# Optimization experiments

Hardware: AMD Instinct MI355X
Metric: run time of the kernel (lower is better)

## Reference

```python
import math
import jax
import jax.numpy as jnp
from jax import lax
import numpy as np

D_MODEL = 1024
BATCH = 16
SEQ = 4096
DEPTH = 2

CTX_LEN = 256
GRID_W = 64

SWA_HEADS = 4
SWA_KV_HEADS = 2
SWA_HEAD_DIM = 64
SWA_WINDOW = 128
SWA_BLOCK = 128
DN_HEADS = 4
DN_HEAD_DIM = 64
DN_CONV = 5
DN_CHUNK = 64
RET_HEADS = 4
RET_QK_DIM = 32
RET_V_DIM = 64
RET_CHUNK = 64
MLA_HEADS = 4
MLA_Q_RANK = 256
MLA_KV_RANK = 128
MLA_NOPE_DIM = 64
MLA_ROPE_DIM = 32
MLA_V_DIM = 64
MLA_BLOCK = 128

D_FF = 4 * D_MODEL
ROPE_BASE = 10000.0
NORM_EPS = 1e-6
LN_EPS = 1e-5
DEEPNORM_ALPHA = (2 * DEPTH) ** 0.25
DEEPNORM_BETA = (8 * DEPTH) ** -0.25

SWA_Q = SWA_HEADS * SWA_HEAD_DIM
SWA_KV = SWA_KV_HEADS * SWA_HEAD_DIM
DN_W = DN_HEADS * DN_HEAD_DIM
RET_QK = RET_HEADS * RET_QK_DIM
RET_V = RET_HEADS * RET_V_DIM
MLA_OUT = MLA_HEADS * MLA_V_DIM
MIX_WIDTH = SWA_Q + DN_W + RET_V + MLA_OUT
IN_SPLITS = (SWA_Q, SWA_KV, SWA_KV, 3 * DN_W, DN_W, 4 * DN_HEADS, RET_QK, RET_QK, RET_V, RET_V,
             MLA_Q_RANK, MLA_KV_RANK, MLA_ROPE_DIM)
IN_WIDTH = sum(IN_SPLITS)


F32 = jnp.float32


def layer_norm(x, g, b):
    xf = x.astype(F32)
    mu = jnp.mean(xf, axis=-1, keepdims=True)
    var = jnp.mean(jnp.square(xf - mu), axis=-1, keepdims=True)
    return ((xf - mu) * lax.rsqrt(var + LN_EPS) * g.astype(F32) + b.astype(F32)).astype(x.dtype)


def rms_norm(x, g):
    xf = x.astype(F32)
    return (xf * lax.rsqrt(jnp.mean(xf * xf, axis=-1, keepdims=True) + NORM_EPS) * g.astype(F32)).astype(x.dtype)


def head_layer_norm(o, g):
    b_, t_, h_, d_ = o.shape
    mu = jnp.mean(o, axis=-1, keepdims=True)
    var = jnp.mean(jnp.square(o - mu), axis=-1, keepdims=True)
    return ((o - mu) * lax.rsqrt(var + NORM_EPS)).reshape(b_, t_, h_ * d_) * g.astype(F32)


def l2norm(t):
    return t * lax.rsqrt(jnp.sum(t * t, axis=-1, keepdims=True) + NORM_EPS)


def rope_freqs(dim):
    return ROPE_BASE ** (-jnp.arange(0, dim, 2, dtype=F32) / dim)


def axial_rope(rows, rot_dim):
    row = jnp.broadcast_to(jnp.arange(rows, dtype=F32)[:, None], (rows, GRID_W)).reshape(-1)
    col = jnp.broadcast_to(jnp.arange(GRID_W, dtype=F32)[None, :], (rows, GRID_W)).reshape(-1)
    inv = rope_freqs(rot_dim // 2)
    ang = jnp.concatenate([row[:, None] * inv, col[:, None] * inv], axis=-1)
    return jnp.cos(ang), jnp.sin(ang)


def sequence_rope(n_tok, rot_dim):
    ang = jnp.arange(n_tok, dtype=F32)[:, None] * rope_freqs(rot_dim)
    return jnp.cos(ang), jnp.sin(ang)


def apply_rope(x, cos, sin):
    xf = x.astype(F32)
    x1, x2 = jnp.split(xf, 2, axis=-1)
    c = cos[:, None, :]
    s = sin[:, None, :]
    return jnp.concatenate([x1 * c - x2 * s, x1 * s + x2 * c], axis=-1).astype(x.dtype)


def _flip_t(t):
    return jnp.flip(t, axis=2)


def _split_columns(z):
    idx = np.cumsum(np.array(IN_SPLITS))[:-1].tolist()
    return jnp.split(z, idx, axis=-1)


def short_conv(x, w):
    k_width, ch = w.shape
    pad = k_width // 2
    return lax.conv_general_dilated(x, w[:, None, :].astype(x.dtype), window_strides=(1,),
                                    padding=[(pad, pad)], dimension_numbers=('NWC', 'WIO', 'NWC'),
                                    feature_group_count=ch)


def swa_group(q, k, v, qc, kc, vc, sink, cos, sin, with_ctx_out):
    b_, s_, _ = q.shape
    l_ = kc.shape[1]
    grp = SWA_HEADS // SWA_KV_HEADS
    w_ = SWA_BLOCK
    nb = s_ // w_
    d = SWA_HEAD_DIM
    scale = d ** -0.5
    q = apply_rope(q.reshape(b_, s_, SWA_HEADS, d), cos, sin).reshape(b_, nb, w_, SWA_KV_HEADS, grp, d)
    k = apply_rope(k.reshape(b_, s_, SWA_KV_HEADS, d), cos, sin)
    v = v.reshape(b_, s_, SWA_KV_HEADS, d)
    kc = kc.reshape(b_, l_, SWA_KV_HEADS, d)
    vc = vc.reshape(b_, l_, SWA_KV_HEADS, d)

    def band(t):
        tp = jnp.pad(t, ((0, 0), (w_, w_), (0, 0), (0, 0))).reshape(b_, nb + 2, w_, SWA_KV_HEADS, d)
        return jnp.concatenate([tp[:, :-2], tp[:, 1:-1], tp[:, 2:]], axis=2)

    kb, vb = band(k), band(v)
    qpos = jnp.arange(s_).reshape(nb, w_)
    kpos = (jnp.arange(nb) * w_ - w_)[:, None] + jnp.arange(3 * w_)[None, :]
    rel = kpos[:, None, :] - qpos[:, :, None]
    valid = (jnp.abs(rel) <= SWA_WINDOW) & (kpos >= 0)[:, None, :] & (kpos < s_)[:, None, :]
    sink_hg = sink.astype(F32).reshape(SWA_KV_HEADS, grp)
    s_loc = jnp.where(valid, jnp.einsum('bnqhgd,bnkhd->bhgnqk', q, kb).astype(F32) * scale, -jnp.inf)
    s_ctx = jnp.einsum('bnqhgd,bkhd->bhgnqk', q, kc).astype(F32) * scale
    s_sink = jnp.broadcast_to(sink_hg[None, :, :, None, None, None], s_ctx.shape[:-1] + (1,))
    p = jax.nn.softmax(jnp.concatenate([s_loc, s_ctx, s_sink], axis=-1), axis=-1).astype(v.dtype)
    y = (jnp.einsum('bhgnqk,bnkhd->bnqhgd', p[..., :3 * w_], vb)
         + jnp.einsum('bhgnqk,bkhd->bnqhgd', p[..., 3 * w_:3 * w_ + l_], vc)).reshape(b_, s_, SWA_Q)
    yc = None
    if with_ctx_out:
        qcg = qc.reshape(b_, l_, SWA_KV_HEADS, grp, d)
        sc = jnp.einsum('bqhgd,bkhd->bhgqk', qcg, kc).astype(F32) * scale
        ss = jnp.broadcast_to(sink_hg[None, :, :, None, None], sc.shape[:-1] + (1,))
        pc = jax.nn.softmax(jnp.concatenate([sc, ss], axis=-1), axis=-1).astype(vc.dtype)
        yc = jnp.einsum('bhgqk,bkhd->bqhgd', pc[..., :l_], vc).reshape(b_, l_, SWA_Q)
    return y, yc


def _delta_update(s, w_i, u_i, kt_i, gl_i):
    v_new = u_i - jnp.einsum('bhcd,bhde->bhce', w_i, s)
    s_new = s * jnp.exp(gl_i)[..., None, None] + jnp.einsum('bhcd,bhce->bhde', kt_i, v_new)
    return s_new, v_new


def gated_delta_chunked(q, k, v, log_g, beta, state0):
    b_, h_, t_, dk = k.shape
    dv = v.shape[-1]
    c_ = DN_CHUNK
    n = t_ // c_
    k = k.reshape(b_, h_, n, c_, dk)
    v = v.reshape(b_, h_, n, c_, dv)
    g_cum = jnp.cumsum(log_g.reshape(b_, h_, n, c_), axis=-1)
    beta = beta.reshape(b_, h_, n, c_, 1)
    incl = jnp.tril(jnp.ones((c_, c_), bool))
    strict = jnp.tril(jnp.ones((c_, c_), bool), -1)
    decay = jnp.exp(jnp.where(incl, g_cum[..., :, None] - g_cum[..., None, :], -jnp.inf))
    kb = k * beta
    a_mat = jnp.where(strict, jnp.einsum('bhncd,bhnsd->bhncs', kb, k) * decay, 0.0)
    lhs = a_mat + jnp.eye(c_, dtype=a_mat.dtype)
    rhs = jnp.concatenate([kb * jnp.exp(g_cum)[..., None], v * beta], axis=-1)
    wu = lax.linalg.triangular_solve(lhs, rhs, left_side=True, lower=True)
    w, u = wu[..., :dk], wu[..., dk:]
    g_last = g_cum[..., -1]
    k_tail = k * jnp.exp(g_last[..., None] - g_cum)[..., None]
    chunks = lambda t: jnp.moveaxis(t, 2, 0)
    if q is None:
        def step_state(s, inp):
            s_new, _ = _delta_update(s, *inp)
            return s_new, None
        s_last, _ = lax.scan(step_state, state0, (chunks(w), chunks(u), chunks(k_tail), chunks(g_last)))
        return None, s_last
    q = q.reshape(b_, h_, n, c_, dk)
    qk = jnp.einsum('bhncd,bhnsd->bhncs', q, k) * decay
    q_dec = q * jnp.exp(g_cum)[..., None]

    def step(s, inp):
        w_i, u_i, kt_i, gl_i, qd_i, qk_i = inp
        s_new, v_new = _delta_update(s, w_i, u_i, kt_i, gl_i)
        o_i = jnp.einsum('bhcd,bhde->bhce', qd_i, s) + jnp.einsum('bhcs,bhse->bhce', qk_i, v_new)
        return s_new, o_i

    s_last, o = lax.scan(step, state0, (chunks(w), chunks(u), chunks(k_tail), chunks(g_last),
                                        chunks(q_dec), chunks(qk)))
    return jnp.moveaxis(o, 0, 2).reshape(b_, h_, t_, dv), s_last


def deltanet_group(qkv, z, ab, qkv_c, z_c, ab_c, conv_w, a_log, dt_bias, norm_g, with_ctx_out):
    def prep(qkv_, ab_):
        b_, t_, _ = qkv_.shape
        y = jax.nn.silu(short_conv(qkv_, conv_w)).astype(F32)
        q, k, v = [t.reshape(b_, t_, DN_HEADS, DN_HEAD_DIM).transpose(0, 2, 1, 3) for t in jnp.split(y, 3, axis=-1)]
        q = l2norm(q) * DN_HEAD_DIM ** -0.5
        k = l2norm(k)
        ab_ = ab_.astype(F32).reshape(b_, t_, 2, 2, DN_HEADS)
        log_g = -jnp.exp(a_log.astype(F32)) * jax.nn.softplus(ab_[:, :, :, 0] + dt_bias.astype(F32))
        beta = jax.nn.sigmoid(ab_[:, :, :, 1])
        return q, k, v, log_g.transpose(2, 0, 3, 1), beta.transpose(2, 0, 3, 1)

    def out(o, z_):
        b_, t_, _ = z_.shape
        o = rms_norm(o.transpose(0, 2, 1, 3), norm_g) * jax.nn.silu(z_.astype(F32)).reshape(b_, t_, DN_HEADS, DN_HEAD_DIM)
        return o.reshape(b_, t_, DN_W).astype(z_.dtype)

    qc, kc, vc, lgc, bc = prep(qkv_c, ab_c)
    q, k, v, lg, bt = prep(qkv, ab)
    zero = jnp.zeros((qkv.shape[0], DN_HEADS, DN_HEAD_DIM, DN_HEAD_DIM), F32)
    oc_f, s_f = gated_delta_chunked(qc if with_ctx_out else None, kc, vc, lgc[0], bc[0], zero)
    oc_b, s_b = gated_delta_chunked(_flip_t(qc) if with_ctx_out else None, _flip_t(kc), _flip_t(vc),
                                    _flip_t(lgc[1]), _flip_t(bc[1]), zero)
    o_f, _ = gated_delta_chunked(q, k, v, lg[0], bt[0], s_f)
    o_b, _ = gated_delta_chunked(_flip_t(q), _flip_t(k), _flip_t(v), _flip_t(lg[1]), _flip_t(bt[1]), s_b)
    y = out(o_f + _flip_t(o_b), z)
    yc = out(oc_f + _flip_t(oc_b), z_c) if with_ctx_out else None
    return y, yc

# ... rest of the reference not shown
```

## Files before the change

kernel.hip:

```cpp
#include <hip/hip_runtime.h>
#include <hip/hip_cooperative_groups.h>
#include <cstdio>
namespace cg = cooperative_groups;

#define DI __device__ __forceinline__
typedef unsigned short u16;
typedef unsigned int u32;
using bf16x8 = __attribute__((ext_vector_type(8))) short;
using s16x4 = __attribute__((ext_vector_type(4))) short;
using f32x16 = __attribute__((ext_vector_type(16))) float;
typedef __bf16 bfv2 __attribute__((ext_vector_type(2)));
typedef float flv2 __attribute__((ext_vector_type(2)));
#define MFMA(a, b, c) __builtin_amdgcn_mfma_f32_32x32x16_bf16((a), (b), (c), 0, 0, 0)
#define VHALF ((int)__builtin_amdgcn_readfirstlane((int)(threadIdx.x >> 8)))
#define VTID ((int)(threadIdx.x & 255))
#define VB ((int)(blockIdx.x * 2 + VHALF))
#define VG ((int)(gridDim.x * 2))

constexpr int NB = 16, TT = 4096, LC = 256, DM = 1024, NLAT = NB * TT, NCTX = NB * LC, ROWS = NLAT + NCTX;
constexpr int ZW = 2816, DFF = 4096, NPOS = TT + LC;
constexpr int AP = 1152;
constexpr int WP = 1152;
constexpr int WP2 = 4224;
constexpr int HP = 4224;
constexpr int KVP = 576;
constexpr float LOG2E = 1.4426950408889634f;
constexpr float DN_ALPHA = 1.4142135623730951f;
constexpr int C_AQ = 0, C_AK = 256, C_AV = 384, C_BQKV = 512, C_BZ = 1280, C_BAB = 1536, C_CQ = 1552, C_CK = 1680,
              C_CV = 1808, C_CG = 2064, C_DCQ = 2320, C_DCKV = 2576, C_DKR = 2704;

constexpr size_t al256(size_t x) { return (x + 255) & ~size_t(255); }
constexpr size_t SZ_WIN = (size_t)ZW * WP * 2, SZ_WOUT = (size_t)DM * WP * 2, SZ_WFF = (size_t)DFF * WP * 2,
                 SZ_WUQ = 384 * 256 * 2, SZ_WUKV = 512 * 128 * 2;
constexpr size_t O_WIN = 0;
constexpr size_t O_WOUT = O_WIN + 2 * SZ_WIN;
constexpr size_t O_WFF1 = O_WOUT + 2 * SZ_WOUT;
constexpr size_t O_WFF2 = O_WFF1 + 2 * SZ_WFF;
constexpr size_t O_WUQ = O_WFF2 + 2 * SZ_WFF;
constexpr size_t O_WUKV = O_WUQ + 2 * SZ_WUQ;
constexpr size_t O_MOD = O_WUKV + 2 * SZ_WUKV;
constexpr size_t O_TAB = al256(O_MOD + 2 * 17 * 6144 * 4);
constexpr size_t O_CNT = O_TAB + (size_t)TT * 64 * 8;
constexpr size_t O_GRAW = O_CNT + 256;
constexpr size_t O_G2 = O_GRAW + (size_t)ROWS * 16 * 4;
constexpr size_t O_XC = O_G2 + (size_t)ROWS * 16 * 4;
constexpr size_t O_ACT = O_XC + (size_t)NCTX * DM * 4;
constexpr size_t O_Z = O_ACT + (size_t)ROWS * AP * 2;
constexpr size_t O_QA = O_Z + (size_t)ROWS * ZW * 2;
constexpr size_t O_KA = O_QA + (size_t)NB * 4 * NPOS * 64 * 2;
constexpr size_t O_QD = O_KA + (size_t)NB * 2 * NPOS * 64 * 2;
constexpr size_t O_KVD = O_QD + (size_t)ROWS * 384 * 2;
constexpr size_t O_KR = O_KVD + (size_t)ROWS * KVP * 2;
constexpr size_t O_QKVB = O_KR + (size_t)ROWS * 32 * 2;
constexpr size_t O_OB = O_QKVB + (size_t)ROWS * 768 * 2;
constexpr size_t O_QC = O_OB + (size_t)ROWS * 256 * 2;
constexpr size_t O_KC = O_QC + (size_t)ROWS * 128 * 2;
constexpr size_t WS_END = O_KC + (size_t)ROWS * 128 * 2;
static_assert(O_Z + (size_t)ROWS * HP * 2 <= WS_END, "hid alias");
static_assert((size_t)DM * WP2 * 2 <= SZ_WFF, "ff2 weights");
static_assert(WS_END <= (size_t)1073741824, "workspace");

constexpr int LDS_BYTES = 73728;

struct Params {
  const float *x, *c, *ctx, *c_ctx, *ada_w, *ada_b, *w_in, *swa_sink, *dn_conv_w, *dn_a_log, *dn_dt_bias, *dn_norm_g,
      *ret_l1m, *ret_norm_g, *mla_q_norm, *mla_w_uq, *mla_kv_norm, *mla_w_ukv, *w_out, *ln1_g, *ln1_b, *w_ff1, *w_ff2,
      *ln2_g, *ln2_b;
  float* out;
  unsigned char* ws;
};

DI u16 f2bf(float x) { return __builtin_bit_cast(u16, (__bf16)x); }
DI float bf2f(u16 v) { return __uint_as_float(((u32)v) << 16); }
DI u32 pack2(float a, float b) {
  flv2 f = {a, b};
  bfv2 v = __builtin_convertvector(f, bfv2);
  return __builtin_bit_cast(u32, v);
}
DI float bflo(u32 u) { return __uint_as_float(u << 16); }
DI float bfhi(u32 u) { return __uint_as_float(u & 0xffff0000u); }
DI int crow(int reg, int h) { return (reg & 3) + 8 * (reg >> 2) + 4 * h; }
DI float wave_sum(float v) {
#pragma unroll
  for (int o = 32; o >= 1; o >>= 1) v += __shfl_xor(v, o);
  return v;
}
DI float siluf(float x) { return x / (1.f + __expf(-x)); }
DI f32x16 zero16() {
  f32x16 z;
#pragma unroll
  for (int i = 0; i < 16; ++i) z[i] = 0.f;
  return z;
}

DI void scat8s(u16* base, int stride, const uint4& v, float f) {
  base[0 * stride] = f2bf(bflo(v.x) * f); base[1 * stride] = f2bf(bfhi(v.x) * f);
  base[2 * stride] = f2bf(bflo(v.y) * f); base[3 * stride] = f2bf(bfhi(v.y) * f);
  base[4 * stride] = f2bf(bflo(v.z) * f); base[5 * stride] = f2bf(bfhi(v.z) * f);
  base[6 * stride] = f2bf(bflo(v.w) * f); base[7 * stride] = f2bf(bfhi(v.w) * f);
}
DI void scat8r(u16* base, int stride, const uint4& v) {
  base[0 * stride] = (u16)(v.x & 0xffffu); base[1 * stride] = (u16)(v.x >> 16);
  base[2 * stride] = (u16)(v.y & 0xffffu); base[3 * stride] = (u16)(v.y >> 16);
  base[4 * stride] = (u16)(v.z & 0xffffu); base[5 * stride] = (u16)(v.z >> 16);
  base[6 * stride] = (u16)(v.w & 0xffffu); base[7 * stride] = (u16)(v.w >> 16);
}
DI float sumsq8(const uint4& u) {
  float s = 0.f, a;
  a = bflo(u.x); s += a * a; a = bfhi(u.x); s += a * a;
  a = bflo(u.y); s += a * a; a = bfhi(u.y); s += a * a;
  a = bflo(u.z); s += a * a; a = bfhi(u.z); s += a * a;
  a = bflo(u.w); s += a * a; a = bfhi(u.w); s += a * a;
  return s;
}
typedef u32 u32x4 __attribute__((ext_vector_type(4)));
DI u32x4 ldg16(const u16* p) { return *(const u32x4*)p; }
DI void unpack8(const u32x4& u, float* f) {
  f[0] = bflo(u[0]); f[1] = bfhi(u[0]); f[2] = bflo(u[1]); f[3] = bfhi(u[1]);
  f[4] = bflo(u[2]); f[5] = bfhi(u[2]); f[6] = bflo(u[3]); f[7] = bfhi(u[3]);
}
DI u32x4 pack8(const float* f) {
  u32x4 o;
  o[0] = pack2(f[0], f[1]); o[1] = pack2(f[2], f[3]); o[2] = pack2(f[4], f[5]); o[3] = pack2(f[6], f[7]);
  return o;
}
DI float* xrow(const Params& p, int row) {
  return row < NLAT ? p.out + (size_t)row * DM : (float*)(p.ws + O_XC) + (size_t)(row - NLAT) * DM;
}
DI const float* xrow0(const Params& p, int row) {
  return row < NLAT ? p.x + (size_t)row * DM : p.ctx + (size_t)(row - NLAT) * DM;
}
DI int rowb(int row) { return row < NLAT ? (row >> 12) : 16; }

constexpr int CSL = 132;
constexpr int GS = 72;
template <typename Epi>
DI void gemm_tile(const u16* __restrict__ A, int lda, const u16* __restrict__ Bt, int ldb, int K, char* lds, Epi epi) {
  u16* As = (u16*)lds;
  u16* Bs = As + 256 * GS;
  float* Cs = (float*)lds;
  int tid_ = VTID;
  asm volatile("" : "+v"(tid_));
  const int tid = tid_, wave = tid >> 6, lane = tid & 63, r = lane & 31, h = lane >> 5;
  const int wm = wave >> 1, wn = wave & 1;
  f32x16 acc[4][2];
#pragma unroll
  for (int i = 0; i < 4; ++i)
#pragma unroll
    for (int j = 0; j < 2; ++j) acc[i][j] = zero16();
  const int lrow = tid >> 3, lcol = (tid & 7) * 8;
  const u16* Ap = A + (size_t)lrow * lda + lcol;
  const u16* Bp = Bt + (size_t)lrow * ldb + lcol;
  u16* Aw = As + lrow * GS + lcol;
  u16* Bw = Bs + lrow * GS + lcol;
  u32x4 ra[8], rb[4];
#define GT_LOAD(k0)                                                                 \
  {                                                                                 \
    _Pragma("unroll") for (int i_ = 0; i_ < 8; ++i_) ra[i_] = ldg16(Ap + (size_t)(i_ * 32) * lda + (k0)); \
    _Pragma("unroll") for (int i_ = 0; i_ < 4; ++i_) rb[i_] = ldg16(Bp + (size_t)(i_ * 32) * ldb + (k0)); \
  }
#define GT_STORE()                                                                  \
  {                                                                                 \
    _Pragma("unroll") for (int i_ = 0; i_ < 8; ++i_) *(u32x4*)(Aw + i_ * 32 * GS) = ra[i_]; \
    _Pragma("unroll") for (int i_ = 0; i_ < 4; ++i_) *(u32x4*)(Bw + i_ * 32 * GS) = rb[i_]; \
  }
#define GT_COMPUTE()                                                                              \
  _Pragma("unroll") for (int ks = 0; ks < 4; ++ks) {                                              \
    bf16x8 fa[4], fb[2];                                                                          \
    _Pragma("unroll") for (int i_ = 0; i_ < 4; ++i_)                                              \
      fa[i_] = *(const bf16x8*)(As + (wm * 128 + i_ * 32 + r) * GS + ks * 16 + 8 * h);            \
    _Pragma("unroll") for (int j_ = 0; j_ < 2; ++j_)                                              \
      fb[j_] = *(const bf16x8*)(Bs + (wn * 64 + j_ * 32 + r) * GS + ks * 16 + 8 * h);             \
    _Pragma("unroll") for (int i_ = 0; i_ < 4; ++i_)                                              \
      _Pragma("unroll") for (int j_ = 0; j_ < 2; ++j_) acc[i_][j_] = MFMA(fa[i_], fb[j_], acc[i_][j_]); \
  }
  const int nk = K >> 6;
  GT_LOAD(0);
  for (int kt = 0; kt + 1 < nk; ++kt) {
    __syncthreads();
    GT_STORE();
    __syncthreads();
    GT_LOAD((kt + 1) << 6);
    GT_COMPUTE();
  }
  __syncthreads();
  GT_STORE();
  __syncthreads();
  GT_COMPUTE();
#pragma unroll 1
  for (int half = 0; half < 2; ++half) {
    __syncthreads();
    if (wm == half) {
#pragma unroll
      for (int i = 0; i < 4; ++i)
#pragma unroll
        for (int j = 0; j < 2; ++j)
#pragma unroll
          for (int g = 0; g < 16; ++g) Cs[(i * 32 + crow(g, h)) * CSL + wn * 64 + j * 32 + r] = acc[i][j][g];
    }
    __syncthreads();
    epi(half);
  }
}

constexpr int CSW = 264;
template <typename Epi>
DI void gemm_tile512(const u16* __restrict__ A, int lda, const u16* __restrict__ Bt, int ldb, int K, char* lds_all, Epi epi) {
  constexpr int STG = 2 * 256 * GS;
  u16* S0 = (u16*)lds_all;
  float* Cs = (float*)lds_all;
// ... 878 lines not shown
  *(uint4*)dst = o;
}

DI void dn_chain(const Params& p, int chain, char* lds) {
  int tid_ = VTID;
  asm volatile("" : "+v"(tid_));
  const int tid = tid_, wave = tid >> 6, lane = tid & 63, r = lane & 31, h = lane >> 5;
  const int wm = wave >> 1, wn = wave & 1;
  const int b = chain >> 3, hh = (chain >> 1) & 3, dir = chain & 1;
  u16* kA = (u16*)lds;
  u16* St = kA + 64 * LS;
  u16* R1 = St + 64 * LS;
  u16* R2 = R1 + 64 * LS;
  u16* R3 = R2 + 64 * LS;
  u16* R4 = R3 + 64 * LS;
  u16* R5 = R4 + 64 * LS;
  float* gc = (float*)(R5 + 64 * LS);
  float* bt = gc + 64;
  const u16* QKVB = (const u16*)(p.ws + O_QKVB);
  const float* G2 = (const float*)(p.ws + O_G2);
  u16* OUT = dir ? (u16*)(p.ws + O_OB) : (u16*)(p.ws + O_ACT) + 256;
  const int opitch = dir ? 256 : AP;
  __syncthreads();
  for (int e = tid; e < 64 * LS / 2; e += 256) ((u32*)St)[e] = 0u;
  f32x16 S = zero16();
  const int lc = tid >> 3, lp = (tid & 7) * 8;
  auto rowof = [&](int n, int c) -> int {
    int cn, base, len;
    if (n < 4) { cn = n; base = NLAT + b * LC; len = LC; } else { cn = n - 4; base = b * TT; len = TT; }
    int pos = cn * 64 + c;
    return base + (dir ? len - 1 - pos : pos);
  };
  uint4 pk0, pk1, pq0, pq1, pv0, pv1;
  float pg = 0.f, pb = 0.f;
#define DN_LOAD(n)                                                                      \
  {                                                                                     \
    const u16* s0_ = QKVB + (size_t)rowof((n), lc) * 768 + hh * 64 + lp;                \
    const u16* s1_ = QKVB + (size_t)rowof((n), lc + 32) * 768 + hh * 64 + lp;           \
    pq0 = *(const uint4*)s0_; pk0 = *(const uint4*)(s0_ + 256); pv0 = *(const uint4*)(s0_ + 512); \
    pq1 = *(const uint4*)s1_; pk1 = *(const uint4*)(s1_ + 256); pv1 = *(const uint4*)(s1_ + 512); \
    if (tid < 64) {                                                                     \
      const float* g_ = G2 + (size_t)rowof((n), tid) * 16 + dir * 4 + hh;               \
      pg = g_[0]; pb = g_[8];                                                           \
    }                                                                                   \
  }
  DN_LOAD(0);
  for (int n = 0; n < 68; ++n) {
    const uint4 ck0 = pk0, ck1 = pk1, cq0 = pq0, cq1 = pq1, cv0 = pv0, cv1 = pv1;
    float cgv = pg, cbv = pb;
    __syncthreads();
    if (tid < 64) {
      float v = cgv;
#pragma unroll
      for (int o = 1; o < 64; o <<= 1) { float t = __shfl_up(v, o); if (lane >= o) v += t; }
      gc[tid] = v; bt[tid] = cbv;
    }
    *(uint4*)(kA + lc * LS + lp) = ck0;
    *(uint4*)(kA + (lc + 32) * LS + lp) = ck1;
    if (n + 1 < 68) DN_LOAD(n + 1);
    __syncthreads();
    const float gl = gc[63];
    f32x16 T;
    {
      f32x16 kk = mm64<4>(kA, LS, kA, LS, wm, wn, r, h);
      const int s = wn * 32 + r;
      const float gs = gc[s];
#pragma unroll
      for (int g = 0; g < 16; ++g) {
        int c = wm * 32 + crow(g, h);
        float v = (s < c) ? bt[c] * kk[g] * __expf(gc[c] - gs) : 0.f;
        kk[g] = v;
        T[g] = (c == s) ? 1.f : (((c >> 1) == (s >> 1)) ? -v : 0.f);
      }
      st_transp(R1, LS, kk, wm, wn, r, h);
      st_transp(R2, LS, T, wm, wn, r, h);
    }
    __syncthreads();
    for (int k = 1; k < 6; ++k) {
      f32x16 M = mm64t<4>(R1, LS, R2, LS, wm, wn, r, h, lane);
      st_transp(R4, LS, M, wm, wn, r, h);
      __syncthreads();
      f32x16 X = mm64t<4>(R2, LS, R4, LS, wm, wn, r, h, lane);
      {
        const int s = wn * 32 + r;
#pragma unroll
        for (int g = 0; g < 16; ++g) {
          int c = wm * 32 + crow(g, h);
          if ((c >> (k + 1)) == (s >> (k + 1)) && (c >> k) != (s >> k)) T[g] -= X[g];
        }
      }
      __syncthreads();
      st_transp(R2, LS, T, wm, wn, r, h);
      __syncthreads();
    }
    {
      const float fb0 = bt[lc], fk0 = fb0 * __expf(gc[lc]);
      const float fb1 = bt[lc + 32], fk1 = fb1 * __expf(gc[lc + 32]);
      st8s(R1 + lc * LS + lp, ck0, fk0);
      st8s(R1 + (lc + 32) * LS + lp, ck1, fk1);
      st8s(R3 + lc * LS + lp, cv0, fb0);
      st8s(R3 + (lc + 32) * LS + lp, cv1, fb1);
    }
    __syncthreads();
    f32x16 W = mm64x<4, true, true>(R2, LS, R1, LS, wm, wn, r, h, lane);
    f32x16 U = mm64x<4, true, true>(R2, LS, R3, LS, wm, wn, r, h, lane);
    st_transp(R4, LS, W, wm, wn, r, h);
    __syncthreads();
    {
      f32x16 ws = mm64t<4>(R4, LS, St, LS, wm, wn, r, h, lane);
#pragma unroll
      for (int g = 0; g < 16; ++g) U[g] -= ws[g];
      st_transp(R1, LS, U, wm, wn, r, h);
    }
    *(uint4*)(R2 + lc * LS + lp) = cq0;
    *(uint4*)(R2 + (lc + 32) * LS + lp) = cq1;
    st8s(R5 + lc * LS + lp, ck0, __expf(gl - gc[lc]));
    st8s(R5 + (lc + 32) * LS + lp, ck1, __expf(gl - gc[lc + 32]));
    __syncthreads();
    {
      f32x16 qk = mm64<4>(R2, LS, kA, LS, wm, wn, r, h);
      const int s = wn * 32 + r;
      const float gs = gc[s];
#pragma unroll
      for (int g = 0; g < 16; ++g) {
        int c = wm * 32 + crow(g, h);
        qk[g] = (s <= c) ? qk[g] * __expf(gc[c] - gs) : 0.f;
      }
      st_transp(R3, LS, qk, wm, wn, r, h);
    }
    __syncthreads();
    {
      f32x16 o1 = mm64<4>(R2, LS, St, LS, wm, wn, r, h);
      f32x16 o2 = mm64t<4>(R3, LS, R1, LS, wm, wn, r, h, lane);
      f32x16 sn = mm64x<4, true, false>(R5, LS, R1, LS, wm, wn, r, h, lane);
      const float egl = __expf(gl);
#pragma unroll
      for (int g = 0; g < 16; ++g) {
        int c = wm * 32 + crow(g, h);
        float ov = o1[g] * __expf(gc[c]) + o2[g];
        OUT[(size_t)rowof(n, c) * opitch + hh * 64 + wn * 32 + r] = f2bf(ov);
        S[g] = S[g] * egl + sn[g];
      }
    }
    __syncthreads();
    st_transp(St, LS, S, wm, wn, r, h);
  }
}

DI void ret_chain(const Params& p, int layer, int chain, char* lds) {
  int tid_ = VTID;
  asm volatile("" : "+v"(tid_));
  const int tid = tid_, wave = tid >> 6, lane = tid & 63, r = lane & 31, h = lane >> 5;
  const int wm = wave >> 1, wn = wave & 1;
  const int b = chain >> 2, hh = chain & 3;
  constexpr int L4 = 40;
  u16* qA = (u16*)lds;
  u16* kA = qA + 64 * L4;
  u16* kT = kA + 64 * L4;
  u16* vT = kT + 64 * LS;
  u16* QK = vT + 64 * LS;
  u16* Rt = QK + 64 * LS;
  float* Ot = (float*)(Rt + 64 * L4);
  const u16* QC = (const u16*)(p.ws + O_QC);
  const u16* KC = (const u16*)(p.ws + O_KC);
  const u16* Z = (const u16*)(p.ws + O_Z);
  u16* act = (u16*)(p.ws + O_ACT);
  const int lc = tid >> 2, lp4 = (tid & 3) * 8;
  const int vc = tid >> 3, vp = (tid & 7) * 8;
  for (int dir = 0; dir < 2; ++dir) {
    const float lg = log1pf(-expf(p.ret_l1m[layer * 8 + dir * 4 + hh]));
    __syncthreads();
    for (int e = tid; e < 64 * L4 / 2; e += 256) ((u32*)Rt)[e] = 0u;
    for (int e = tid; e < 64 * LS / 2; e += 256) ((u32*)kT)[e] = 0u;
    f32x16 R = zero16();
    auto rowof = [&](int n, int c) -> int {
      int cn, base, len;
      if (n < 4) { cn = n; base = NLAT + b * LC; len = LC; } else { cn = n - 4; base = b * TT; len = TT; }
      int pos = cn * 64 + c;
      return base + (dir ? len - 1 - pos : pos);
    };
    uint4 pq, pk, pv0, pv1;
#define RET_LOAD(n)                                                                                   \
  {                                                                                                   \
    const int row_ = rowof((n), lc);                                                                  \
    pq = *(const uint4*)(QC + (size_t)row_ * 128 + hh * 32 + lp4);                                    \
    pk = *(const uint4*)(KC + (size_t)row_ * 128 + hh * 32 + lp4);                                    \
    pv0 = *(const uint4*)(Z + (size_t)rowof((n), vc) * ZW + C_CV + hh * 64 + vp);                     \
    pv1 = *(const uint4*)(Z + (size_t)rowof((n), vc + 32) * ZW + C_CV + hh * 64 + vp);                \
  }
    RET_LOAD(0);
    for (int n = 0; n < 68; ++n) {
      __syncthreads();
      *(uint4*)(qA + lc * L4 + lp4) = pq;
      *(uint4*)(kA + lc * L4 + lp4) = pk;
      scat8s(kT + lp4 * LS + lc, LS, pk, __expf((float)(63 - lc) * lg));
      scat8r(vT + vp * LS + vc, LS, pv0);
      scat8r(vT + vp * LS + vc + 32, LS, pv1);
      if (n + 1 < 68) RET_LOAD(n + 1);
      u16 gt[16], orf[16];
#pragma unroll
      for (int ci = 0; ci < 16; ++ci) gt[ci] = Z[(size_t)rowof(n, wave * 16 + ci) * ZW + C_CG + hh * 64 + lane];
#pragma unroll
      for (int g = 0; g < 16; ++g) orf[g] = act[(size_t)rowof(n, wm * 32 + crow(g, h)) * AP + 512 + hh * 64 + wn * 32 + r];
      __syncthreads();
      {
        f32x16 qk = mm64<2>(qA, L4, kA, L4, wm, wn, r, h);
        const int s = wn * 32 + r;
#pragma unroll
        for (int g = 0; g < 16; ++g) {
          int c = wm * 32 + crow(g, h);
          qk[g] = (s <= c) ? qk[g] * __expf((float)(c - s) * lg) : 0.f;
        }
        st_straight(QK, LS, qk, wm, wn, r, h);
      }
      __syncthreads();
      {
        f32x16 o1 = mm64<4>(QK, LS, vT, LS, wm, wn, r, h);
        f32x16 o2 = mm64<2>(qA, L4, Rt, L4, wm, wn, r, h);
        f32x16 rn = mm64<4>(kT, LS, vT, LS, wm, wn, r, h);
        const float gch = __expf(64.f * lg);
#pragma unroll
        for (int g = 0; g < 16; ++g) {
          int c = wm * 32 + crow(g, h);
          float ov = o1[g] + __expf((float)(c + 1) * lg) * o2[g];
          size_t oi = (size_t)rowof(n, c) * AP + 512 + hh * 64 + wn * 32 + r;
          if (dir == 0) act[oi] = f2bf(ov);
          else Ot[c * 65 + wn * 32 + r] = ov + bf2f(orf[g]);
          R[g] = R[g] * gch + rn[g];
        }
      }
      __syncthreads();
      if (wm == 0) st_transp(Rt, L4, R, wm, wn, r, h);
      if (dir == 1) {
        const float gn = p.ret_norm_g[layer * 256 + hh * 64 + lane];
#pragma unroll
        for (int ci = 0; ci < 16; ++ci) {
          int c = wave * 16 + ci;
          float v = Ot[c * 65 + lane];
          float mean = wave_sum(v) * (1.f / 64.f);
          float d = v - mean;
          float var = wave_sum(d * d) * (1.f / 64.f);
          int row = rowof(n, c);
          float gate = bf2f(gt[ci]);
          act[(size_t)row * AP + 512 + hh * 64 + lane] = f2bf(d * rsqrtf(var + 1e-6f) * gn * siluf(gate));
        }
      }
    }
  }
}

DI void mixer_phase(const Params& p, int layer, char* lds, char* lds_all, int* s_tile) {
  int* cnt = (int*)(p.ws + O_CNT) + layer;
  const int nattn = layer == 0 ? 2176 : 2048;
  const int total = 128 + 64 + 2 * nattn;
  for (;;) {
    __syncthreads();
    if (threadIdx.x == 0) *s_tile = atomicAdd(cnt, 1);
    __syncthreads();
    const int t = 2 * (*s_tile) + VHALF;
    if (t >= total) break;
    if (t < 128) dn_chain(p, t, lds);
    else if (t < 192) ret_chain(p, layer, t - 128, lds);
    else if (t < 192 + nattn) mla_attn(p, t - 192, lds_all);
    else swa_attn(p, layer, t - 192 - nattn, lds_all);
  }
}

DI void dn_finalize(const Params& p, int layer, int nrows) {
  int tid_ = VTID;
  asm volatile("" : "+v"(tid_));
  const int tid = tid_;
  const u16* OB = (const u16*)(p.ws + O_OB);
  const u16* Z = (const u16*)(p.ws + O_Z);
  u16* act = (u16*)(p.ws + O_ACT);
  const int ntask = nrows * 32, stride = VG * 256;
  for (int id0 = VB * 256 + tid; id0 < ntask; id0 += 4 * stride) {
    u32x4 a[4], b[4], z[4];
#pragma unroll
    for (int u = 0; u < 4; ++u) {
      const int id = id0 + u * stride;
      const bool ok = id < ntask;
      const int row = ok ? (id >> 5) : 0, c8 = id & 31;
      a[u] = ldg16(act + (size_t)row * AP + 256 + c8 * 8);
      b[u] = ldg16(OB + (size_t)row * 256 + c8 * 8);
      z[u] = ldg16(Z + (size_t)row * ZW + C_BZ + c8 * 8);
    }
#pragma unroll
    for (int u = 0; u < 4; ++u) {
      const int id = id0 + u * stride;
      const int row = id >> 5, c8 = id & 31;
      float fa[8], fb[8], fz[8], o[8];
      unpack8(a[u], fa); unpack8(b[u], fb); unpack8(z[u], fz);
      float ss = 0.f;
#pragma unroll
      for (int e = 0; e < 8; ++e) { o[e] = fa[e] + fb[e]; ss += o[e] * o[e]; }
      ss += __shfl_xor(ss, 1); ss += __shfl_xor(ss, 2); ss += __shfl_xor(ss, 4);
      const float rn = rsqrtf(ss * (1.f / 64.f) + 1e-6f);
      const float4 g0 = *(const float4*)(p.dn_norm_g + layer * 64 + (c8 & 7) * 8), g1 = *(const float4*)(p.dn_norm_g + layer * 64 + (c8 & 7) * 8 + 4);
      const float gg[8] = {g0.x, g0.y, g0.z, g0.w, g1.x, g1.y, g1.z, g1.w};
#pragma unroll
      for (int e = 0; e < 8; ++e) o[e] = o[e] * rn * gg[e] * siluf(fz[e]);
      if (id < ntask) *(u32x4*)(act + (size_t)row * AP + 256 + c8 * 8) = pack8(o);
    }
  }
}

DI void gbar(const Params& p, unsigned& target) {
  unsigned* bar = (unsigned*)(p.ws + O_CNT + 128);
  target += gridDim.x;
  __syncthreads();
  if (threadIdx.x == 0) {
    __builtin_amdgcn_fence(__ATOMIC_RELEASE, "agent");
    __hip_atomic_fetch_add(bar, 1u, __ATOMIC_RELAXED, __HIP_MEMORY_SCOPE_AGENT);
    while (__hip_atomic_load(bar, __ATOMIC_RELAXED, __HIP_MEMORY_SCOPE_AGENT) < target) __builtin_amdgcn_s_sleep(2);
    __builtin_amdgcn_fence(__ATOMIC_ACQUIRE, "agent");
  }
  __syncthreads();
}

__global__ void __launch_bounds__(512, 2) fwd_megakernel(Params p) {
  __shared__ __attribute__((aligned(16))) char lds_all[2 * LDS_BYTES];
  __shared__ int s_tile;
  char* lds = lds_all + VHALF * LDS_BYTES;
  cg::grid_group grid = cg::this_grid();
  if (p.ws == nullptr) grid.sync();
  unsigned bt = 0;
  phase0a(p, lds);
  gbar(p, bt);
  modulate_rows(p, 0, ROWS);
  gbar(p, bt);
  for (int layer = 0; layer < 2; ++layer) {
    const int nrows = layer == 0 ? ROWS : NLAT;
    gemm_phase(p, layer, 0, ROWS, lds_all);
    gbar(p, bt);
    prep_phase(p, layer, lds);
    gbar(p, bt);
    mixer_phase(p, layer, lds, lds_all, &s_tile);
    gbar(p, bt);
    dn_finalize(p, layer, nrows);
    gbar(p, bt);
    gemm_phase(p, layer, 1, nrows, lds_all);
    gbar(p, bt);
    ln_rows(p, p.ln1_g + layer * DM, p.ln1_b + layer * DM, nrows, layer, 3, true);
    gbar(p, bt);
    gemm_phase(p, layer, 2, nrows, lds_all);
    gbar(p, bt);
    gemm_phase(p, layer, 3, nrows, lds_all);
    gbar(p, bt);
    ln_rows(p, p.ln2_g + layer * DM, p.ln2_b + layer * DM, nrows, layer == 0 ? 1 : 0, 0, layer == 0);
    if (layer == 0) gbar(p, bt);
  }
}

extern "C" void kernel_launch(void* const* d_in, const int* in_sizes, int n_in, void* d_out, int out_size, void* d_ws,
                              size_t ws_size, hipStream_t stream) {
  static int grid_blocks = 0;
  if (!grid_blocks) {
    int dev = 0, cus = 0, per_cu = 0;
    hipGetDevice(&dev);
    hipDeviceGetAttribute(&cus, hipDeviceAttributeMultiprocessorCount, dev);
    hipOccupancyMaxActiveBlocksPerMultiprocessor(&per_cu, fwd_megakernel, 512, 0);
    if (per_cu < 1) per_cu = 1;
    if (per_cu > 1) per_cu = 1;
    grid_blocks = cus * per_cu;
    if (ws_size < WS_END) fprintf(stderr, "kernel_launch: workspace too small: %zu < %zu\n", ws_size, (size_t)WS_END);
  }
  Params p{};
  const float** f = (const float**)&p;
  for (int i = 0; i < 25; ++i) f[i] = (const float*)d_in[i];
  p.out = (float*)d_out;
  p.ws = (unsigned char*)d_ws;
  hipMemsetAsync((char*)d_ws + O_CNT, 0, 256, stream);
  void* args[] = {&p};
  hipError_t e = hipLaunchCooperativeKernel((void*)fwd_megakernel, dim3(grid_blocks), dim3(512), args, 0, stream);
  if (e != hipSuccess) fprintf(stderr, "cooperative launch failed: %s (grid %d)\n", hipGetErrorString(e), grid_blocks);
}
```

Before: 8.370 ms.

## Split retention directions into independent chains and move group-norm into finalize pass

Each retention (batch, head) chain used to run the forward and backward directions one after the other within a single work item. They now run as separate work items, which doubles the retention task count. The backward direction writes to a new workspace buffer, and the sum, group norm and SiLU gate move into the dn_finalize pass. This shortens the longest serial chain in the mixer phase and uses a cheaper LDS layout for the k/v operands. The cost is an extra global buffer plus an extra read/write pass in finalize.

```diff
diff --git a/kernel.hip b/kernel.hip
--- a/kernel.hip
+++ b/kernel.hip
@@ -55,7 +55,8 @@
 constexpr size_t O_OB = O_QKVB + (size_t)ROWS * 768 * 2;
 constexpr size_t O_QC = O_OB + (size_t)ROWS * 256 * 2;
 constexpr size_t O_KC = O_QC + (size_t)ROWS * 128 * 2;
-constexpr size_t WS_END = O_KC + (size_t)ROWS * 128 * 2;
+constexpr size_t O_ORB = O_KC + (size_t)ROWS * 128 * 2;
+constexpr size_t WS_END = O_ORB + (size_t)ROWS * 256 * 2;
 static_assert(O_Z + (size_t)ROWS * HP * 2 <= WS_END, "hid alias");
 static_assert((size_t)DM * WP2 * 2 <= SZ_WFF, "ff2 weights");
 static_assert(WS_END <= (size_t)1073741824, "workspace");
@@ -1240,34 +1241,30 @@
   asm volatile("" : "+v"(tid_));
   const int tid = tid_, wave = tid >> 6, lane = tid & 63, r = lane & 31, h = lane >> 5;
   const int wm = wave >> 1, wn = wave & 1;
-  const int b = chain >> 2, hh = chain & 3;
+  const int b = chain >> 3, hh = (chain >> 1) & 3, dir = chain & 1;
   constexpr int L4 = 40;
   u16* qA = (u16*)lds;
   u16* kA = qA + 64 * L4;
-  u16* kT = kA + 64 * L4;
-  u16* vT = kT + 64 * LS;
-  u16* QK = vT + 64 * LS;
+  u16* ks = kA + 64 * L4;
+  u16* vs = ks + 64 * LS;
+  u16* QK = vs + 64 * LS;
   u16* Rt = QK + 64 * LS;
-  float* Ot = (float*)(Rt + 64 * L4);
   const u16* QC = (const u16*)(p.ws + O_QC);
   const u16* KC = (const u16*)(p.ws + O_KC);
   const u16* Z = (const u16*)(p.ws + O_Z);
-  u16* act = (u16*)(p.ws + O_ACT);
+  u16* OUT = dir ? (u16*)(p.ws + O_ORB) : (u16*)(p.ws + O_ACT) + 512;
+  const int opitch = dir ? 256 : AP;
   const int lc = tid >> 2, lp4 = (tid & 3) * 8;
   const int vc = tid >> 3, vp = (tid & 7) * 8;
-  for (int dir = 0; dir < 2; ++dir) {
-    const float lg = log1pf(-expf(p.ret_l1m[layer * 8 + dir * 4 + hh]));
-    __syncthreads();
-    for (int e = tid; e < 64 * L4 / 2; e += 256) ((u32*)Rt)[e] = 0u;
-    for (int e = tid; e < 64 * LS / 2; e += 256) ((u32*)kT)[e] = 0u;
-    f32x16 R = zero16();
-    auto rowof = [&](int n, int c) -> int {
-      int cn, base, len;
-      if (n < 4) { cn = n; base = NLAT + b * LC; len = LC; } else { cn = n - 4; base = b * TT; len = TT; }
-      int pos = cn * 64 + c;
-      return base + (dir ? len - 1 - pos : pos);
-    };
-    uint4 pq, pk, pv0, pv1;
+  const float lg = log1pf(-expf(p.ret_l1m[layer * 8 + dir * 4 + hh]));
+  f32x16 R = zero16();
+  auto rowof = [&](int n, int c) -> int {
+    int cn, base, len;
+    if (n < 4) { cn = n; base = NLAT + b * LC; len = LC; } else { cn = n - 4; base = b * TT; len = TT; }
+    int pos = cn * 64 + c;
+    return base + (dir ? len - 1 - pos : pos);
+  };
+  uint4 pq, pk, pv0, pv1;
 #define RET_LOAD(n)                                                                                   \
   {                                                                                                   \
     const int row_ = rowof((n), lc);                                                                  \
@@ -1276,62 +1273,42 @@
     pv0 = *(const uint4*)(Z + (size_t)rowof((n), vc) * ZW + C_CV + hh * 64 + vp);                     \
     pv1 = *(const uint4*)(Z + (size_t)rowof((n), vc + 32) * ZW + C_CV + hh * 64 + vp);                \
   }
-    RET_LOAD(0);
-    for (int n = 0; n < 68; ++n) {
-      __syncthreads();
-      *(uint4*)(qA + lc * L4 + lp4) = pq;
-      *(uint4*)(kA + lc * L4 + lp4) = pk;
-      scat8s(kT + lp4 * LS + lc, LS, pk, __expf((float)(63 - lc) * lg));
-      scat8r(vT + vp * LS + vc, LS, pv0);
-      scat8r(vT + vp * LS + vc + 32, LS, pv1);
-      if (n + 1 < 68) RET_LOAD(n + 1);
-      u16 gt[16], orf[16];
-#pragma unroll
-      for (int ci = 0; ci < 16; ++ci) gt[ci] = Z[(size_t)rowof(n, wave * 16 + ci) * ZW + C_CG + hh * 64 + lane];
-#pragma unroll
-      for (int g = 0; g < 16; ++g) orf[g] = act[(size_t)rowof(n, wm * 32 + crow(g, h)) * AP + 512 + hh * 64 + wn * 32 + r];
-      __syncthreads();
-      {
-        f32x16 qk = mm64<2>(qA, L4, kA, L4, wm, wn, r, h);
-        const int s = wn * 32 + r;
-#pragma unroll
-        for (int g = 0; g < 16; ++g) {
-          int c = wm * 32 + crow(g, h);
-          qk[g] = (s <= c) ? qk[g] * __expf((float)(c - s) * lg) : 0.f;
-        }
-        st_straight(QK, LS, qk, wm, wn, r, h);
-      }
-      __syncthreads();
-      {
-        f32x16 o1 = mm64<4>(QK, LS, vT, LS, wm, wn, r, h);
-        f32x16 o2 = mm64<2>(qA, L4, Rt, L4, wm, wn, r, h);
-        f32x16 rn = mm64<4>(kT, LS, vT, LS, wm, wn, r, h);
-        const float gch = __expf(64.f * lg);
-#pragma unroll
-        for (int g = 0; g < 16; ++g) {
-          int c = wm * 32 + crow(g, h);
-          float ov = o1[g] + __expf((float)(c + 1) * lg) * o2[g];
-          size_t oi = (size_t)rowof(n, c) * AP + 512 + hh * 64 + wn * 32 + r;
-          if (dir == 0) act[oi] = f2bf(ov);
-          else Ot[c * 65 + wn * 32 + r] = ov + bf2f(orf[g]);
-          R[g] = R[g] * gch + rn[g];
-        }
-      }
-      __syncthreads();
-      if (wm == 0) st_transp(Rt, L4, R, wm, wn, r, h);
-      if (dir == 1) {
-        const float gn = p.ret_norm_g[layer * 256 + hh * 64 + lane];
-#pragma unroll
-        for (int ci = 0; ci < 16; ++ci) {
-          int c = wave * 16 + ci;
-          float v = Ot[c * 65 + lane];
-          float mean = wave_sum(v) * (1.f / 64.f);
-          float d = v - mean;
-          float var = wave_sum(d * d) * (1.f / 64.f);
-          int row = rowof(n, c);
-          float gate = bf2f(gt[ci]);
-          act[(size_t)row * AP + 512 + hh * 64 + lane] = f2bf(d * rsqrtf(var + 1e-6f) * gn * siluf(gate));
-        }
+  RET_LOAD(0);
+  for (int n = 0; n < 68; ++n) {
+    __syncthreads();
+    *(uint4*)(qA + lc * L4 + lp4) = pq;
+    *(uint4*)(kA + lc * L4 + lp4) = pk;
+    st8s(ks + lc * L4 + lp4, pk, __expf((float)(63 - lc) * lg));
+    *(uint4*)(vs + vc * LS + vp) = pv0;
+    *(uint4*)(vs + (vc + 32) * LS + vp) = pv1;
+    if (wm == 0) st_transp(Rt, L4, R, wm, wn, r, h);
+    if (n + 1 < 68) RET_LOAD(n + 1);
+    __syncthreads();
+    {
+      f32x16 qk = mm64<2>(qA, L4, kA, L4, wm, wn, r, h);
+      const int s = wn * 32 + r;
+#pragma unroll
+      for (int g = 0; g < 16; ++g) {
+        int c = wm * 32 + crow(g, h);
+        qk[g] = (s <= c) ? qk[g] * __expf((float)(c - s) * lg) : 0.f;
+      }
+      st_transp(QK, LS, qk, wm, wn, r, h);
+    }
+    __syncthreads();
+    {
+      f32x16 o1 = mm64x<4, true, true>(QK, LS, vs, LS, wm, wn, r, h, lane);
+      f32x16 o2 = mm64<2>(qA, L4, Rt, L4, wm, wn, r, h);
+      const float gch = __expf(64.f * lg);
+#pragma unroll
+      for (int g = 0; g < 16; ++g) {
+        int c = wm * 32 + crow(g, h);
+        float ov = o1[g] + __expf((float)(c + 1) * lg) * o2[g];
+        OUT[(size_t)rowof(n, c) * opitch + hh * 64 + wn * 32 + r] = f2bf(ov);
+      }
+      if (wm == 0) {
+        f32x16 rn = mm64x<4, true, true>(ks, L4, vs, LS, wm, wn, r, h, lane);
+#pragma unroll
+        for (int g = 0; g < 16; ++g) R[g] = R[g] * gch + rn[g];
       }
     }
   }
@@ -1340,7 +1317,7 @@
 DI void mixer_phase(const Params& p, int layer, char* lds, char* lds_all, int* s_tile) {
   int* cnt = (int*)(p.ws + O_CNT) + layer;
   const int nattn = layer == 0 ? 2176 : 2048;
-  const int total = 128 + 64 + 2 * nattn;
+  const int total = 128 + 128 + 2 * nattn;
   for (;;) {
     __syncthreads();
     if (threadIdx.x == 0) *s_tile = atomicAdd(cnt, 1);
@@ -1348,9 +1325,9 @@
     const int t = 2 * (*s_tile) + VHALF;
     if (t >= total) break;
     if (t < 128) dn_chain(p, t, lds);
-    else if (t < 192) ret_chain(p, layer, t - 128, lds);
-    else if (t < 192 + nattn) mla_attn(p, t - 192, lds_all);
-    else swa_attn(p, layer, t - 192 - nattn, lds_all);
+    else if (t < 256) ret_chain(p, layer, t - 128, lds);
+    else if (t < 256 + nattn) mla_attn(p, t - 256, lds_all);
+    else swa_attn(p, layer, t - 256 - nattn, lds_all);
   }
 }
 
@@ -1389,6 +1366,41 @@
 #pragma unroll
       for (int e = 0; e < 8; ++e) o[e] = o[e] * rn * gg[e] * siluf(fz[e]);
       if (id < ntask) *(u32x4*)(act + (size_t)row * AP + 256 + c8 * 8) = pack8(o);
+    }
+  }
+  const u16* ORB = (const u16*)(p.ws + O_ORB);
+  for (int id0 = VB * 256 + tid; id0 < ntask; id0 += 4 * stride) {
+    u32x4 a[4], b[4], z[4];
+#pragma unroll
+    for (int u = 0; u < 4; ++u) {
+      const int id = id0 + u * stride;
+      const bool ok = id < ntask;
+      const int row = ok ? (id >> 5) : 0, c8 = id & 31;
+      a[u] = ldg16(act + (size_t)row * AP + 512 + c8 * 8);
+      b[u] = ldg16(ORB + (size_t)row * 256 + c8 * 8);
+      z[u] = ldg16(Z + (size_t)row * ZW + C_CG + c8 * 8);
+    }
+#pragma unroll
+    for (int u = 0; u < 4; ++u) {
+      const int id = id0 + u * stride;
+      const int row = id >> 5, c8 = id & 31;
+      float fa[8], fb[8], fz[8], o[8];
+      unpack8(a[u], fa); unpack8(b[u], fb); unpack8(z[u], fz);
+      float sm = 0.f;
+#pragma unroll
+      for (int e = 0; e < 8; ++e) { o[e] = fa[e] + fb[e]; sm += o[e]; }
+      sm += __shfl_xor(sm, 1); sm += __shfl_xor(sm, 2); sm += __shfl_xor(sm, 4);
+      const float mean = sm * (1.f / 64.f);
+      float ss = 0.f;
+#pragma unroll
+      for (int e = 0; e < 8; ++e) { o[e] -= mean; ss += o[e] * o[e]; }
+      ss += __shfl_xor(ss, 1); ss += __shfl_xor(ss, 2); ss += __shfl_xor(ss, 4);
+      const float rn = rsqrtf(ss * (1.f / 64.f) + 1e-6f);
+      const float4 g0 = *(const float4*)(p.ret_norm_g + layer * 256 + c8 * 8), g1 = *(const float4*)(p.ret_norm_g + layer * 256 + c8 * 8 + 4);
+      const float gg[8] = {g0.x, g0.y, g0.z, g0.w, g1.x, g1.y, g1.z, g1.w};
+#pragma unroll
+      for (int e = 0; e < 8; ++e) o[e] = o[e] * rn * gg[e] * siluf(fz[e]);
+      if (id < ntask) *(u32x4*)(act + (size_t)row * AP + 512 + c8 * 8) = pack8(o);
     }
   }
 }
```

Measured after the change: 8.120 ms. 1.03x faster.
